# Performance work log

Hardware: AMD Instinct MI355X
Metric: run time of the kernel (lower is better)

Reference implementation:

```python
import jax, jax.numpy as jnp
from jax import lax

D_MODEL = 1024
BATCH = 8
SEQ = 2048
DEPTH = 4
DEC_BATCH = 128
DEC_SEQ = 8
PAST_LEN = 16384

A_WIDTH = D_MODEL // 2
A_HEAD = 64
A_HEADS = A_WIDTH // A_HEAD
A_W_RANK = 64
A_A_RANK = 64
A_G_RANK = 128
A_COLS = 3 * A_WIDTH + A_W_RANK + A_A_RANK + A_G_RANK
GN_EPS = 64e-5
B_WIDTH = D_MODEL // 2
POOL_WINDOWS = (2, 4, 8, 16)
B_GROUPS = len(POOL_WINDOWS)
B_GROUP = B_WIDTH // B_GROUPS
POOL_BUF = max(POOL_WINDOWS) - 1
B_COLS = B_WIDTH
C_WIDTH = D_MODEL // 2
C_HEAD = 128
C_HEADS = C_WIDTH // C_HEAD
CONV_W = 4
CHUNK = 64
C_COLS = 4 * C_WIDTH + 2 * C_HEADS
N_MEM = 256
M_HEADS = 4
M_HEAD = 64
M_WIDTH = M_HEADS * M_HEAD
M_COLS = M_WIDTH
N_BRANCH = 4
G_COLS = N_BRANCH * D_MODEL
N_IN = A_COLS + B_COLS + C_COLS + M_COLS + G_COLS
BR_WIDTH = A_WIDTH + B_WIDTH + C_WIDTH + M_WIDTH
D_FF = 2 * D_MODEL
ALPHA = (2.0 * DEPTH) ** 0.25
BETA = (8.0 * DEPTH) ** -0.25
LN_EPS = 1e-5
F32 = jnp.float32


def layer_norm(x, g, b):
    xf = x.astype(F32)
    mu = jnp.mean(xf, axis=-1, keepdims=True)
    var = jnp.mean(jnp.square(xf - mu), axis=-1, keepdims=True)
    return ((xf - mu) * lax.rsqrt(var + LN_EPS) * g.astype(F32) + b.astype(F32)).astype(x.dtype)


def l2_normalize(x):
    xf = x.astype(F32)
    return xf * lax.rsqrt(jnp.sum(xf * xf, axis=-1, keepdims=True) + 1e-12)


def swiglu(x, w_in, w_out):
    gate, up = jnp.split(x @ w_in, 2, axis=-1)
    return (jax.nn.silu(gate) * up) @ w_out


def rwkv7_branch(pa, shift_prev, s0, mu, w0, w_up, a0, a_up, g_up, k_k, k_a, r_k, gn_w, gn_b):
    bsz, seq, _ = pa.shape
    prev = jnp.concatenate([shift_prev[:, None, :], pa[:, :-1]], axis=1)
    xm = pa + (prev - pa) * mu
    r, k, v, xw, xa, xg = jnp.split(
        xm, [A_WIDTH, 2 * A_WIDTH, 3 * A_WIDTH, 3 * A_WIDTH + A_W_RANK, 3 * A_WIDTH + A_W_RANK + A_A_RANK], axis=-1)
    z = (w0 + jnp.tanh(xw) @ w_up).astype(F32)
    decay = jnp.exp(-jnp.exp(-jax.nn.softplus(-z) - 0.5))
    a = jax.nn.sigmoid((a0 + xa @ a_up).astype(F32))
    g = jax.nn.sigmoid(xg) @ g_up
    heads = lambda t: t.astype(F32).reshape(bsz, seq, A_HEADS, A_HEAD)
    kk = l2_normalize(heads(k * k_k))
    k = heads(k * (1.0 + (a - 1.0) * k_a))
    r, v, decay, a = heads(r), heads(v), heads(decay), heads(a)

    def step(s, inp):
        r_t, w_t, k_t, v_t, kk_t, a_t = inp
        sa = jnp.einsum('bhvk,bhk->bhv', s, kk_t)
        s = (s * w_t[:, :, None, :] - sa[..., None] * (kk_t * a_t)[:, :, None, :]
             + v_t[..., None] * k_t[:, :, None, :])
        return s, jnp.einsum('bhvk,bhk->bhv', s, r_t)

    xs = tuple(jnp.moveaxis(t, 1, 0) for t in (r, decay, k, v, kk, a))
    s_new, y = lax.scan(step, s0.astype(F32), xs)
    y = jnp.moveaxis(y, 0, 1)
    mean = jnp.mean(y, axis=-1, keepdims=True)
    var = jnp.mean(jnp.square(y - mean), axis=-1, keepdims=True)
    y = ((y - mean) * lax.rsqrt(var + GN_EPS)).reshape(bsz, seq, A_WIDTH) * gn_w + gn_b
    bonus = jnp.sum(r * k * r_k.astype(F32), axis=-1, keepdims=True) * v
    out = (y + bonus.reshape(bsz, seq, A_WIDTH)) * g
    return out.astype(pa.dtype), pa[:, -1], s_new.astype(s0.dtype)


def pool_branch(pb, buf, pool_w, pool_scale, pos0):
    bsz, seq, _ = pb.shape
    ext = jnp.concatenate([buf, pb], axis=1)
    cs = jnp.pad(jnp.cumsum(ext.astype(F32), axis=1), ((0, 0), (1, 0), (0, 0)))
    t = jnp.arange(seq)
    means = []
    for j, w in enumerate(POOL_WINDOWS):
        sl = slice(j * B_GROUP, (j + 1) * B_GROUP)
        hi = cs[:, POOL_BUF + 1:POOL_BUF + 1 + seq, sl]
        lo = cs[:, POOL_BUF + 1 - w:POOL_BUF + 1 - w + seq, sl]
        count = jnp.minimum(pos0 + t + 1, w).astype(F32)[None, :, None]
        means.append((hi - lo) / count)
    pooled = jnp.concatenate(means, axis=-1) - pb.astype(F32)
    out = jnp.einsum('blgc,gcd->blgd', pooled.reshape(bsz, seq, B_GROUPS, B_GROUP), pool_w.astype(F32))
    out = out.reshape(bsz, seq, B_WIDTH) * pool_scale
    return out.astype(pb.dtype), ext[:, -POOL_BUF:]


def gated_delta_chunked(q, k, v, beta, g, s0):
    bsz, seq, nh, dk = q.shape
    pad = (-seq) % CHUNK
    n = (seq + pad) // CHUNK

    def to_blocks(t):
        t = jnp.pad(t.astype(F32), [(0, 0), (0, pad)] + [(0, 0)] * (t.ndim - 2))
        t = t.reshape((bsz, n, CHUNK) + t.shape[2:])
        return jnp.moveaxis(t, (1, 3), (0, 2))

    qb, kb, vb, bb, gb = to_blocks(q), to_blocks(k), to_blocks(v), to_blocks(beta), to_blocks(g)
    cum = jnp.cumsum(gb, axis=-1)
    incl = jnp.tril(jnp.ones((CHUNK, CHUNK), dtype=bool))
    strict = jnp.tril(jnp.ones((CHUNK, CHUNK), dtype=bool), -1)
    diff = cum[..., :, None] - cum[..., None, :]
    decay = jnp.where(incl, jnp.exp(jnp.where(incl, diff, 0.0)), 0.0)
    k_beta = kb * bb[..., None]
    lmat = jnp.where(strict, jnp.einsum('nbhcd,nbhsd->nbhcs', k_beta, kb) * decay, 0.0)
    eye = jnp.eye(CHUNK, dtype=F32)
    tmat = lax.linalg.triangular_solve(eye + lmat, jnp.broadcast_to(eye, lmat.shape),
                                       left_side=True, lower=True, unit_diagonal=True)
    u = tmat @ (vb * bb[..., None])
    w = tmat @ (k_beta * jnp.exp(cum)[..., None])
    aqk = jnp.einsum('nbhcd,nbhsd->nbhcs', qb, kb) * decay
    g_last = cum[..., -1]
    k_dec = kb * jnp.exp(g_last[..., None] - cum)[..., None]
    q_dec = qb * jnp.exp(cum)[..., None]

    def step(s, inp):
        u_i, w_i, a_i, qd_i, kd_i, gl_i = inp
        v_new = u_i - w_i @ s
        o = qd_i @ s + a_i @ v_new
        s = s * jnp.exp(gl_i)[..., None, None] + jnp.einsum('bhcd,bhce->bhde', kd_i, v_new)
        return s, o

    s_new, o = lax.scan(step, s0, (u, w, aqk, q_dec, k_dec, g_last))
    o = jnp.moveaxis(o, (0, 2), (1, 3)).reshape(bsz, n * CHUNK, nh, vb.shape[-1])[:, :seq]
    return o, s_new


def delta_branch(pc, conv_buf, s0, conv_w, a_log, dt_bias, norm_w):
    bsz, seq, _ = pc.shape
    qkv, zg, b, a = jnp.split(pc, [3 * C_WIDTH, 4 * C_WIDTH, 4 * C_WIDTH + C_HEADS], axis=-1)
    ext = jnp.concatenate([conv_buf, qkv], axis=1)
    conv = ext[:, 0:seq] * conv_w[0]
    for j in range(1, CONV_W):
        conv = conv + ext[:, j:j + seq] * conv_w[j]
    q, k, v = jnp.split(jax.nn.silu(conv), 3, axis=-1)
    heads = lambda t: t.reshape(bsz, seq, C_HEADS, C_HEAD)
    q = l2_normalize(heads(q)) * C_HEAD ** -0.5
    k = l2_normalize(heads(k))
    v = heads(v).astype(F32)
    beta = jax.nn.sigmoid(b.astype(F32))
    g = -jnp.exp(a_log.astype(F32)) * jax.nn.softplus(a.astype(F32) + dt_bias)
    o, s_new = gated_delta_chunked(q, k, v, beta, g, s0.astype(F32))
    o = o * lax.rsqrt(jnp.mean(o * o, axis=-1, keepdims=True) + 1e-6) * norm_w
    o = o * jax.nn.silu(heads(zg).astype(F32))
    return o.reshape(bsz, seq, C_WIDTH).astype(pc.dtype), ext[:, -(CONV_W - 1):], s_new.astype(s0.dtype)


def memory_attention(pm, mem_k, mem_v):
    bsz, seq, _ = pm.shape
    q = pm.reshape(bsz, seq, M_HEADS, M_HEAD)
    s = jnp.einsum('blhd,bmhd->bhlm', q, mem_k).astype(F32) * M_HEAD ** -0.5
    p = jax.nn.softmax(s, axis=-1)
    o = jnp.einsum('bhlm,bmhd->blhd', p.astype(mem_v.dtype), mem_v)
    return o.reshape(bsz, seq, M_WIDTH)


def token_mixing(h, mem_k, mem_v, shift, s_rwkv, pool_buf, conv_buf, s_delta, p, pos0):
    bsz, seq, _ = h.shape
    proj = h @ p['w_in']
    pa, pb, pc, pm, pg = jnp.split(
        proj, [A_COLS, A_COLS + B_COLS, A_COLS + B_COLS + C_COLS, A_COLS + B_COLS + C_COLS + M_COLS], axis=-1)
    oa, shift_new, s_rwkv_new = rwkv7_branch(
        pa, shift, s_rwkv, p['rwkv_mu'], p['rwkv_w0'], p['rwkv_w_up'], p['rwkv_a0'], p['rwkv_a_up'],
        p['rwkv_g_up'], p['rwkv_k_k'], p['rwkv_k_a'], p['rwkv_r_k'], p['rwkv_gn_w'], p['rwkv_gn_b'])
    ob, pool_new = pool_branch(pb, pool_buf, p['pool_w'], p['pool_scale'], pos0)
    oc, conv_new, s_delta_new = delta_branch(
        pc, conv_buf, s_delta, p['delta_conv_w'], p['delta_a_log'], p['delta_dt_bias'], p['delta_norm_w'])
    om = memory_attention(pm, mem_k, mem_v)
    gates = jax.nn.sigmoid(pg.reshape(bsz, seq, N_BRANCH, D_MODEL).astype(F32)).astype(h.dtype)
    wb = p['w_branch']
    bounds = (0, A_WIDTH, A_WIDTH + B_WIDTH, A_WIDTH + B_WIDTH + C_WIDTH, BR_WIDTH)
    merged = None
    for i, o in enumerate((oa, ob, oc, om)):
        term = gates[:, :, i] * (o @ wb[bounds[i]:bounds[i + 1]])
        merged = term if merged is None else merged + term
    return merged @ p['w_out'], (shift_new, s_rwkv_new, pool_new, conv_new, s_delta_new)


def run_trunk(x, mem_k, mem_v, shift, s_rwkv, pool_buf, conv_buf, s_delta, params, pos0):
    new = []
    for l in range(DEPTH):
        p = params[l]
        x = layer_norm(ALPHA * x + 0.5 * swiglu(x, p['ffn1_w_in'], p['ffn1_w_out']), p['ln_g'][0], p['ln_b'][0])
        mix, st = token_mixing(x, mem_k[l], mem_v[l], shift[l], s_rwkv[l], pool_buf[l], conv_buf[l],
                               s_delta[l], p, pos0)
        x = layer_norm(ALPHA * x + mix, p['ln_g'][1], p['ln_b'][1])
        x = layer_norm(ALPHA * x + 0.5 * swiglu(x, p['ffn2_w_in'], p['ffn2_w_out']), p['ln_g'][2], p['ln_b'][2])
        new.append(st)
    shift_n, rwkv_n, pool_n, conv_n, delta_n = [jnp.stack([st[i] for st in new]) for i in range(5)]
    return x, shift_n, rwkv_n, pool_n, conv_n, delta_n


def setup_inputs(seed: int = 0) -> dict:
    key = jax.random.key(seed)
    keys = iter(jax.random.split(key, 64))
# ... rest of the reference not shown
```

## Files before the change

### kernel.hip

```cpp
#include <hip/hip_runtime.h>
#include <hip/hip_cooperative_groups.h>
#include <stdint.h>
#include <cstdio>
namespace cg = cooperative_groups;

typedef unsigned short bf16_t;
typedef short bf16x8 __attribute__((ext_vector_type(8)));
typedef float f32x4 __attribute__((ext_vector_type(4)));
typedef unsigned u32x4 __attribute__((ext_vector_type(4)));

#ifndef MULTI_LAUNCH
#define MULTI_LAUNCH 0
#endif

constexpr int NTOK = 17408;
constexpr int TPROMPT = 16384;
constexpr int PW = 4736;
constexpr int PB = 1792, PC = 2304, PM = 4352, PBA = 4608;
constexpr float ALPHA = 1.6817928305074292f;
constexpr int NPH_LAYER = 13;
constexpr int NPHASES = 1 + 4 * NPH_LAYER;

constexpr size_t O_YP = 0;
constexpr size_t O_YS = O_YP + (size_t)8 * 2048 * 1024;
// ... 47 lines not shown
constexpr size_t OFF_DK = OFF_DQ + al((size_t)NTOK * 512 * 2);
constexpr size_t OFF_DV = OFF_DK + al((size_t)NTOK * 512 * 2);
constexpr size_t OFF_DSC = OFF_DV + al((size_t)NTOK * 512 * 2);
constexpr size_t OFF_BAR = OFF_DSC + al((size_t)NTOK * 4 * 2 * 4);
constexpr size_t OFF_CNT = OFF_BAR + al((size_t)3456 * 4);
constexpr size_t OFF_SZ = OFF_CNT + 1024;
constexpr size_t OFF_G = OFF_SZ + al((size_t)NTOK * 512 * 2);
constexpr size_t WS_TOTAL = OFF_G + al((size_t)NTOK * 4096 * 2);

struct Params { const float* in[37]; float* out; unsigned char* ws; };
typedef const __attribute__((address_space(4))) Params* KP;

enum { I_XP = 0, I_XS, I_MEMP, I_CMK, I_CMV, I_SRWKV, I_SSHIFT, I_SPOOL, I_SDELTA, I_SCONV, I_WIN, I_MU, I_W0, I_WUP, I_A0,
       I_AUP, I_GUP, I_KK, I_KA, I_RK, I_GNW, I_GNB, I_POOLW, I_POOLS, I_CONVW, I_ALOG, I_DTB, I_NORMW, I_WKV, I_WBR,
       I_WOUT, I_F1I, I_F1O, I_F2I, I_F2O, I_LNG, I_LNB };

__device__ __forceinline__ float bf2f(bf16_t h) { return __uint_as_float(((unsigned)h) << 16); }
__device__ __forceinline__ bf16_t f2bf(float f) { unsigned u = __float_as_uint(f); u += 0x7fffu + ((u >> 16) & 1u); return (bf16_t)(u >> 16); }
typedef float f32x2_ __attribute__((ext_vector_type(2)));
typedef __bf16 bf16x2_ __attribute__((ext_vector_type(2)));
__device__ __forceinline__ unsigned pack2(float a, float b) {
    const f32x2_ v = {a, b};
    const bf16x2_ r = __builtin_convertvector(v, bf16x2_);
    return __builtin_bit_cast(unsigned, r);
}
__device__ __forceinline__ float lo2f(unsigned u) { return __uint_as_float(u << 16); }
__device__ __forceinline__ float hi2f(unsigned u) { return __uint_as_float(u & 0xffff0000u); }
__device__ __forceinline__ float sigmoid_(float x) { return __builtin_amdgcn_rcpf(1.f + __expf(-x)); }
__device__ __forceinline__ float silu_(float x) { return x * __builtin_amdgcn_rcpf(1.f + __expf(-x)); }
__device__ __forceinline__ float softplus_(float x) { return fmaxf(x, 0.f) + __logf(1.f + __expf(-fabsf(x))); }
__device__ __forceinline__ float tanh_(float x) { return 1.f - 2.f * __builtin_amdgcn_rcpf(1.f + __expf(2.f * x)); }

__device__ __forceinline__ int tidx() { int t = threadIdx.x; asm volatile("" : "+v"(t)); return t; }
template <int CTRL> __device__ __forceinline__ float dpp_mov(float v) {
    return __int_as_float(__builtin_amdgcn_update_dpp(0, __float_as_int(v), CTRL, 0xf, 0xf, true));
}
__device__ __forceinline__ float red16(float v) {
    v += dpp_mov<0xB1>(v);
    v += dpp_mov<0x4E>(v);
    v += dpp_mov<0x141>(v);
    v += dpp_mov<0x140>(v);
    return v;
}
__device__ __forceinline__ float wave_sum(float v) {
    v = red16(v);
    v += __shfl_xor(v, 16);
    v += __shfl_xor(v, 32);
    return v;
}

__device__ __forceinline__ int mapcol(int kind, int n) {
    if (kind == 0) return n;
    if (kind == 1) return (n & 1) * 2048 + (n >> 1);
    if (kind == 2) { if (n < 4352) return n; if (n < 4608) return n + 8; if (n < 4616) return n - 256; return -1; }
    return n + 4616;
}
__device__ __forceinline__ void conv_job(const float* __restrict__ src, int ld, int K, bf16_t* dst, int Ndst, int kind, float* tile) {
    const int tid_ = tidx();
    const int tilesK = K >> 6, ntiles = tilesK * (Ndst >> 6);
    const int tx = tid_ & 63, ty = tid_ >> 6;
    const int tx2 = tid_ & 31, ty2 = tid_ >> 5;
    float r[16];
    int t = blockIdx.x;
    if (t < ntiles) {
        const int tk = t % tilesK, tn = t / tilesK, k0 = tk << 6, n0 = tn << 6;
        const int sc = mapcol(kind, n0 + tx);
#pragma unroll
        for (int i = 0; i < 16; ++i) r[i] = sc >= 0 ? src[(size_t)(k0 + ty + 4 * i) * ld + sc] : 0.f;
    }
    for (; t < ntiles; t += gridDim.x) {
        const int tk = t % tilesK, tn = t / tilesK, k0 = tk << 6, n0 = tn << 6;
#pragma unroll
        for (int i = 0; i < 16; ++i) tile[(ty + 4 * i) * 65 + tx] = r[i];
        __syncthreads();
        const int tnext = t + gridDim.x;
        if (tnext < ntiles) {
            const int tk2 = tnext % tilesK, tn2 = tnext / tilesK, k2 = tk2 << 6, n2 = tn2 << 6;
            const int sc = mapcol(kind, n2 + tx);
#pragma unroll
            for (int i = 0; i < 16; ++i) r[i] = sc >= 0 ? src[(size_t)(k2 + ty + 4 * i) * ld + sc] : 0.f;
        }
#pragma unroll
        for (int i = 0; i < 8; ++i) {
            const int nn = ty2 + 8 * i;
            *(unsigned*)(dst + (size_t)(n0 + nn) * K + k0 + 2 * tx2) = pack2(tile[(2 * tx2) * 65 + nn], tile[(2 * tx2 + 1) * 65 + nn]);
        }
        __syncthreads();
    }
}
__device__ __forceinline__ void convert_layer_weights(KP p, int l, float* tile) {
    unsigned char* ws = p->ws;
    conv_job(p->in[I_F1I] + (size_t)l * 1024 * 4096, 4096, 1024, (bf16_t*)(ws + OFF_WF1I), 4096, 1, tile);
    conv_job(p->in[I_F1O] + (size_t)l * 2048 * 1024, 1024, 2048, (bf16_t*)(ws + OFF_WF1O), 1024, 0, tile);
    conv_job(p->in[I_F2I] + (size_t)l * 1024 * 4096, 4096, 1024, (bf16_t*)(ws + OFF_WF2I), 4096, 1, tile);
    conv_job(p->in[I_F2O] + (size_t)l * 2048 * 1024, 1024, 2048, (bf16_t*)(ws + OFF_WF2O), 1024, 0, tile);
    conv_job(p->in[I_WIN] + (size_t)l * 1024 * 8712, 8712, 1024, (bf16_t*)(ws + OFF_WP), PW, 2, tile);
    conv_job(p->in[I_WIN] + (size_t)l * 1024 * 8712, 8712, 1024, (bf16_t*)(ws + OFF_WG), 4096, 3, tile);
    conv_job(p->in[I_WBR] + (size_t)l * 1792 * 1024, 1024, 1792, (bf16_t*)(ws + OFF_WB), 1024, 0, tile);
    conv_job(p->in[I_WOUT] + (size_t)l * 1024 * 1024, 1024, 1024, (bf16_t*)(ws + OFF_WO), 1024, 0, tile);
    for (int g = 0; g < 4; ++g)
        conv_job(p->in[I_POOLW] + (size_t)(l * 4 + g) * 16384, 128, 128, (bf16_t*)(ws + OFF_POOLT) + g * 16384, 128, 0, tile);
    conv_job(p->in[I_WUP] + (size_t)l * 64 * 512, 512, 64, (bf16_t*)(ws + OFF_WUP), 512, 0, tile);
    conv_job(p->in[I_AUP] + (size_t)l * 64 * 512, 512, 64, (bf16_t*)(ws + OFF_AUP), 512, 0, tile);
    conv_job(p->in[I_GUP] + (size_t)l * 128 * 512, 512, 128, (bf16_t*)(ws + OFF_GUP), 512, 0, tile);
}

__device__ __forceinline__ void phase_init(KP p, float* tile) {
    const int tid_ = tidx();
    unsigned char* ws = p->ws;
    for (int l = 0; l < 4; ++l)
        conv_job(p->in[I_WKV] + (size_t)l * 1024 * 512, 512, 1024, (bf16_t*)(ws + OFF_WKV) + (size_t)l * 512 * 1024, 512, 0, tile);
    const size_t gt = (size_t)blockIdx.x * 256 + tid_, gs = (size_t)gridDim.x * 256;
    {
        float4* X = (float4*)p->out; uint2* xb = (uint2*)(ws + OFF_XB);
        const float4* xp = (const float4*)p->in[I_XP]; const float4* xs = (const float4*)p->in[I_XS];
        const size_t np4 = (size_t)TPROMPT * 256, n4 = (size_t)NTOK * 256;
        for (size_t i0 = gt; i0 < n4; i0 += 4 * gs) {
            float4 v[4];
#pragma unroll
            for (int u = 0; u < 4; ++u) { const size_t i = i0 + u * gs; if (i < n4) v[u] = i < np4 ? xp[i] : xs[i - np4]; }
#pragma unroll
            for (int u = 0; u < 4; ++u) { const size_t i = i0 + u * gs; if (i < n4) { X[i] = v[u]; xb[i] = make_uint2(pack2(v[u].x, v[u].y), pack2(v[u].z, v[u].w)); } }
        }
    }
    {
        const float4* mp = (const float4*)p->in[I_MEMP]; uint2* mb = (uint2*)(ws + OFF_MEMB);
        for (size_t i = gt; i < (size_t)2048 * 256; i += gs) { float4 v = mp[i]; mb[i] = make_uint2(pack2(v.x, v.y), pack2(v.z, v.w)); }
    }
}

constexpr int LDT = 80;
__device__ __forceinline__ void lds_barrier() {
    asm volatile("s_waitcnt lgkmcnt(0)" ::: "memory");
    __builtin_amdgcn_s_barrier();
    asm volatile("" ::: "memory");
}
template <int NT>
__device__ __forceinline__ void gemm_compute(f32x4 (&acc)[4][NT], const bf16_t* sA, const bf16_t* sB, int wr, int wc, int fr, int fq) {
#pragma unroll
    for (int ks = 0; ks < 2; ++ks) {
        bf16x8 a[4], b[NT];
#pragma unroll
        for (int mt = 0; mt < 4; ++mt) a[mt] = *(const bf16x8*)(sA + (wr * 64 + mt * 16 + fr) * LDT + ks * 32 + fq * 8);
#pragma unroll
        for (int nt = 0; nt < NT; ++nt) b[nt] = *(const bf16x8*)(sB + (wc * 16 * NT + nt * 16 + fr) * LDT + ks * 32 + fq * 8);
        __builtin_amdgcn_s_setprio(1);
#pragma unroll
        for (int mt = 0; mt < 4; ++mt)
#pragma unroll
            for (int nt = 0; nt < NT; ++nt)
                acc[mt][nt] = __builtin_amdgcn_mfma_f32_16x16x32_bf16(b[nt], a[mt], acc[mt][nt], 0, 0, 0);
        __builtin_amdgcn_s_setprio(0);
    }
}
template <int NT>
__device__ __forceinline__ void gemm_tile(f32x4 (&acc)[4][NT], const bf16_t* A, int lda, const bf16_t* B, int ldb, int K, bf16_t* sm) {
    const int tid_ = tidx();
    bf16_t* sA = sm; bf16_t* sB = sm + 128 * LDT;
    const int tid = tid_, lane = tid & 63, wid = tid >> 6, wr = wid >> 1, wc = wid & 1;
    const int fr = lane & 15, fq = lane >> 4;
    const int lrow = tid >> 3, lkc = tid & 7;
    const bf16_t* ga = A + (size_t)lrow * lda + lkc * 8;
    const bf16_t* gb = B + (size_t)lrow * ldb + lkc * 8;
    int sbrow[NT];
    const int sbase = (lrow % NT) * 16 + lrow / NT;
#pragma unroll
    for (int i = 0; i < NT; ++i) sbrow[i] = sbase + (NT == 4 ? (i >> 1) * 64 + (i & 1) * 8 : i * 32);
    u32x4 ra0[4], rb0[NT];
#pragma unroll
    for (int i = 0; i < 4; ++i) ra0[i] = *(const u32x4*)(ga + (size_t)(32 * i) * lda);
#pragma unroll
    for (int i = 0; i < NT; ++i) rb0[i] = *(const u32x4*)(gb + (size_t)(32 * i) * ldb);
    const int nk = K >> 6;
    for (int kt = 0; kt < nk; ++kt) {
        lds_barrier();
#pragma unroll
        for (int i = 0; i < 4; ++i) *(u32x4*)(sA + (lrow + 32 * i) * LDT + lkc * 8) = ra0[i];
#pragma unroll
        for (int i = 0; i < NT; ++i) *(u32x4*)(sB + sbrow[i] * LDT + lkc * 8) = rb0[i];
        lds_barrier();
        if (kt + 1 < nk) {
            ga += 64; gb += 64;
#pragma unroll
            for (int i = 0; i < 4; ++i) ra0[i] = *(const u32x4*)(ga + (size_t)(32 * i) * lda);
#pragma unroll
            for (int i = 0; i < NT; ++i) rb0[i] = *(const u32x4*)(gb + (size_t)(32 * i) * ldb);
        }
        __builtin_amdgcn_sched_barrier(0);
        gemm_compute<NT>(acc, sA, sB, wr, wc, fr, fq);
        __builtin_amdgcn_sched_barrier(0);
    }
}
template <int NT> __device__ __forceinline__ void zero_acc(f32x4 (&acc)[4][NT]) {
#pragma unroll
    for (int mt = 0; mt < 4; ++mt)
#pragma unroll
        for (int nt = 0; nt < NT; ++nt) acc[mt][nt] = (f32x4){0.f, 0.f, 0.f, 0.f};
}

template <int NT>
// ... 1 lines not shown
#pragma unroll
    for (int e = 0; e < 4 * NT; ++e) v[e] = acc[mt][e % NT][e / NT];
}
__device__ __forceinline__ void phase_ffn_in(const bf16_t* xb, const bf16_t* W, bf16_t* H, bf16_t* sm) {
    const int tid_ = tidx();
    const int lane = tid_ & 63, wid = tid_ >> 6, wr = wid >> 1, wc = wid & 1, fr = lane & 15, fq = lane >> 4;
    for (int t = blockIdx.x; t < 136 * 32; t += gridDim.x) {
        const int tm = t >> 5, tn = t & 31;
        f32x4 acc[4][4]; zero_acc<4>(acc);
        gemm_tile<4>(acc, xb + (size_t)tm * 128 * 1024, 1024, W + (size_t)tn * 128 * 1024, 1024, 1024, sm);
#pragma unroll
        for (int mt = 0; mt < 4; ++mt) {
            const int row = tm * 128 + wr * 64 + mt * 16 + fr;
            const int hc = tn * 64 + wc * 32 + fq * 8;
            float v[16]; gather_cols<4>(acc, mt, v);
            u32x4 o;
#pragma unroll
            for (int q = 0; q < 4; ++q) o[q] = pack2(silu_(v[4 * q]) * v[4 * q + 1], silu_(v[4 * q + 2]) * v[4 * q + 3]);
            *(u32x4*)(H + (size_t)row * 2048 + hc) = o;
        }
    }
}
template <int NT>
__device__ __forceinline__ void resid_tile(int tm, int col0, const bf16_t* A, int lda, int K, const bf16_t* W, const float* X, float* Y, float scale, bf16_t* sm) {
    const int tid_ = tidx();
    const int lane = tid_ & 63, wid = tid_ >> 6, wr = wid >> 1, wc = wid & 1, fr = lane & 15, fq = lane >> 4;
    f32x4 acc[4][NT]; zero_acc<NT>(acc);
    gemm_tile<NT>(acc, A + (size_t)tm * 128 * lda, lda, W + (size_t)col0 * K, K, K, sm);
#pragma unroll
    for (int mt = 0; mt < 4; ++mt) {
        const int row = tm * 128 + wr * 64 + mt * 16 + fr;
        const int cbase = col0 + wc * 16 * NT + fq * 4 * NT;
        const size_t o = (size_t)row * 1024 + cbase;
#pragma unroll
        for (int q = 0; q < NT; ++q) {
            const float4 xv = *(const float4*)(X + o + 4 * q);
            *(float4*)(Y + o + 4 * q) = make_float4(ALPHA * xv.x + scale * acc[mt][(4 * q) % NT][(4 * q) / NT], ALPHA * xv.y + scale * acc[mt][(4 * q + 1) % NT][(4 * q + 1) / NT],
                                                    ALPHA * xv.z + scale * acc[mt][(4 * q + 2) % NT][(4 * q + 2) / NT], ALPHA * xv.w + scale * acc[mt][(4 * q + 3) % NT][(4 * q + 3) / NT]);
        }
    }
}
__device__ __forceinline__ void phase_gemm_resid(const bf16_t* A, int lda, int K, const bf16_t* W, const float* X, float* Y, float scale, bf16_t* sm) {
    const int G = gridDim.x, NTILES = 136 * 8;
    const int nfull = (NTILES / G) * G;
    for (int t = blockIdx.x; t < nfull; t += G) resid_tile<4>(t >> 3, (t & 7) * 128, A, lda, K, W, X, Y, scale, sm);
    for (int u = blockIdx.x; u < 2 * (NTILES - nfull); u += G) {
        const int t = nfull + (u >> 1);
        resid_tile<2>(t >> 3, (t & 7) * 128 + (u & 1) * 64, A, lda, K, W, X, Y, scale, sm);
    }
}
__device__ __forceinline__ void phase_proj(const bf16_t* xb, const bf16_t* W, bf16_t* P, bf16_t* sm) {
    const int tid_ = tidx();
    const int lane = tid_ & 63, wid = tid_ >> 6, wr = wid >> 1, wc = wid & 1, fr = lane & 15, fq = lane >> 4;
    for (int t = blockIdx.x; t < 136 * 37; t += gridDim.x) {
        const int tm = t / 37, tn = t % 37;
        f32x4 acc[4][4]; zero_acc<4>(acc);
        gemm_tile<4>(acc, xb + (size_t)tm * 128 * 1024, 1024, W + (size_t)tn * 128 * 1024, 1024, 1024, sm);
#pragma unroll
        for (int mt = 0; mt < 4; ++mt) {
            const int row = tm * 128 + wr * 64 + mt * 16 + fr;
            const int cbase = tn * 128 + wc * 64 + fq * 16;
            float v[16]; gather_cols<4>(acc, mt, v);
            u32x4 o0, o1;
#pragma unroll
            for (int q = 0; q < 4; ++q) { o0[q] = pack2(v[2 * q], v[2 * q + 1]); o1[q] = pack2(v[8 + 2 * q], v[8 + 2 * q + 1]); }
            *(u32x4*)(P + (size_t)row * PW + cbase) = o0;
            *(u32x4*)(P + (size_t)row * PW + cbase + 8) = o1;
        }
    }
}
__device__ __forceinline__ void phase_memkv(KP p, bf16_t* sm) {
    const int tid_ = tidx();
    const int lane = tid_ & 63, wid = tid_ >> 6, wr = wid >> 1, wc = wid & 1, fr = lane & 15, fq = lane >> 4;
    const bf16_t* memb = (const bf16_t*)(p->ws + OFF_MEMB);
    const bf16_t* wkv = (const bf16_t*)(p->ws + OFF_WKV);
    bf16_t* Kp = (bf16_t*)(p->ws + OFF_KP); bf16_t* Vtp = (bf16_t*)(p->ws + OFF_VTP);
    for (int t = blockIdx.x; t < 4 * 16 * 4; t += gridDim.x) {
        const int l = t >> 6, tm = (t >> 2) & 15, tn = t & 3;
        f32x4 acc[4][4]; zero_acc<4>(acc);
        gemm_tile<4>(acc, memb + (size_t)tm * 128 * 1024, 1024, wkv + ((size_t)l * 512 + tn * 128) * 1024, 1024, 1024, sm);
#pragma unroll
        for (int mt = 0; mt < 4; ++mt) {
            const int row = tm * 128 + wr * 64 + mt * 16 + fr;
            const int cbase = tn * 128 + wc * 64 + fq * 16;
            float v[16]; gather_cols<4>(acc, mt, v);
            const int b = row >> 8, key = row & 255;
            const int c2 = cbase & 255, h = c2 >> 6, d0 = c2 & 63;
            float* dst = p->out + (tn < 2 ? O_PMK : O_PMV) + ((size_t)l * 2048 + row) * 256 + c2;
#pragma unroll
            for (int q = 0; q < 4; ++q) *(float4*)(dst + 4 * q) = make_float4(v[4 * q], v[4 * q + 1], v[4 * q + 2], v[4 * q + 3]);
            const size_t hb = ((size_t)((l * 8 + b) * 4 + h)) * 16384;
            if (tn < 2) {
                u32x4 o0, o1;
#pragma unroll
                for (int q = 0; q < 4; ++q) { o0[q] = pack2(v[2 * q], v[2 * q + 1]); o1[q] = pack2(v[8 + 2 * q], v[8 + 2 * q + 1]); }
                *(u32x4*)(Kp + hb + key * 64 + d0) = o0;
                *(u32x4*)(Kp + hb + key * 64 + d0 + 8) = o1;
            } else {
                bf16_t* vt = Vtp + hb + (size_t)d0 * 256 + key;
#pragma unroll
                for (int e = 0; e < 16; ++e) vt[e * 256] = f2bf(v[e]);
            }
        }
    }
}
__device__ __forceinline__ void gate_tile(int t, const bf16_t* xb, const bf16_t* Wg, bf16_t* G, bf16_t* sm) {
    const int tid_ = tidx();
    const int lane = tid_ & 63, wid = tid_ >> 6, wr = wid >> 1, wc = wid & 1, fr = lane & 15, fq = lane >> 4;
    const int tm = t >> 5, tn = t & 31;
    f32x4 acc[4][4]; zero_acc<4>(acc);
    gemm_tile<4>(acc, xb + (size_t)tm * 128 * 1024, 1024, Wg + (size_t)tn * 128 * 1024, 1024, 1024, sm);
#pragma unroll
    for (int mt = 0; mt < 4; ++mt) {
        const int row = tm * 128 + wr * 64 + mt * 16 + fr;
        const int cbase = tn * 128 + wc * 64 + fq * 16;
        float v[16]; gather_cols<4>(acc, mt, v);
        u32x4 o0, o1;
#pragma unroll
        for (int q = 0; q < 4; ++q) {
            o0[q] = pack2(sigmoid_(v[2 * q]), sigmoid_(v[2 * q + 1]));
            o1[q] = pack2(sigmoid_(v[8 + 2 * q]), sigmoid_(v[8 + 2 * q + 1]));
        }
        *(u32x4*)(G + (size_t)row * 4096 + cbase) = o0;
        *(u32x4*)(G + (size_t)row * 4096 + cbase + 8) = o1;
    }
}
__device__ __forceinline__ void phase_merge(const bf16_t* G, const bf16_t* BO, const bf16_t* Wb, bf16_t* M, bf16_t* sm) {
    const int tid_ = tidx();
    const int lane = tid_ & 63, wid = tid_ >> 6, wr = wid >> 1, wc = wid & 1, fr = lane & 15, fq = lane >> 4;
    for (int t = blockIdx.x; t < 136 * 16; t += gridDim.x) {
        const int tm = t >> 4, tn = t & 15;
        const int cbase = tn * 64 + wc * 32 + fq * 8;
        f32x4 accm[4][2]; zero_acc<2>(accm);
#pragma unroll 1
// ... 26 lines not shown
__device__ __forceinline__ void pool_gemm_tile(int t, const bf16_t* pooled, const bf16_t* PoolT, const float* pscale, bf16_t* BO, bf16_t* sm) {
    const int tid_ = tidx();
    const int lane = tid_ & 63, wid = tid_ >> 6, wr = wid >> 1, wc = wid & 1, fr = lane & 15, fq = lane >> 4;
    const int tm = t >> 2, g = t & 3;
    f32x4 acc[4][4]; zero_acc<4>(acc);
    gemm_tile<4>(acc, pooled + (size_t)tm * 128 * 512 + g * 128, 512, PoolT + g * 16384, 128, 128, sm);
    const int cbase = g * 128 + wc * 64 + fq * 16;
    float ps[16];
#pragma unroll
    for (int q = 0; q < 4; ++q) { const float4 s4 = *(const float4*)(pscale + cbase + 4 * q); ps[4 * q] = s4.x; ps[4 * q + 1] = s4.y; ps[4 * q + 2] = s4.z; ps[4 * q + 3] = s4.w; }
#pragma unroll
    for (int mt = 0; mt < 4; ++mt) {
        const int row = tm * 128 + wr * 64 + mt * 16 + fr;
        float v[16]; gather_cols<4>(acc, mt, v);
        u32x4 o0, o1;
#pragma unroll
        for (int q = 0; q < 4; ++q) {
            o0[q] = pack2(v[2 * q] * ps[2 * q], v[2 * q + 1] * ps[2 * q + 1]);
            o1[q] = pack2(v[8 + 2 * q] * ps[8 + 2 * q], v[8 + 2 * q + 1] * ps[8 + 2 * q + 1]);
        }
        *(u32x4*)(BO + (size_t)row * 1792 + 512 + cbase) = o0;
        *(u32x4*)(BO + (size_t)row * 1792 + 512 + cbase + 8) = o1;
    }
}

__device__ __forceinline__ void phase_ln(const float* Y, float* X, bf16_t* xb, const float* g, const float* b) {
    const int tid_ = tidx();
    const int lane = tid_ & 63, wid = tid_ >> 6;
    const int stride = gridDim.x * 4;
    int row = blockIdx.x * 4 + wid;
    float4 v[4], vn[4];
    if (row < NTOK) {
#pragma unroll
        for (int i = 0; i < 4; ++i) v[i] = ((const float4*)(Y + (size_t)row * 1024))[lane + 64 * i];
    }
    float4 gg[4], bb[4];
#pragma unroll
    for (int i = 0; i < 4; ++i) { gg[i] = ((const float4*)g)[lane + 64 * i]; bb[i] = ((const float4*)b)[lane + 64 * i]; }
    for (; row < NTOK; row += stride) {
        const int nrow = row + stride;
        if (nrow < NTOK) {
#pragma unroll
            for (int i = 0; i < 4; ++i) vn[i] = ((const float4*)(Y + (size_t)nrow * 1024))[lane + 64 * i];
        }
        float s = 0.f;
#pragma unroll
        for (int i = 0; i < 4; ++i) s += v[i].x + v[i].y + v[i].z + v[i].w;
        const float mean = wave_sum(s) * (1.f / 1024.f);
        float q = 0.f;
#pragma unroll
        for (int i = 0; i < 4; ++i) {
            v[i].x -= mean; v[i].y -= mean; v[i].z -= mean; v[i].w -= mean;
            q += v[i].x * v[i].x + v[i].y * v[i].y + v[i].z * v[i].z + v[i].w * v[i].w;
        }
        const float rstd = rsqrtf(wave_sum(q) * (1.f / 1024.f) + 1e-5f);
#pragma unroll
        for (int i = 0; i < 4; ++i) {
            const int c4 = lane + 64 * i;
            float4 o;
            o.x = v[i].x * rstd * gg[i].x + bb[i].x; o.y = v[i].y * rstd * gg[i].y + bb[i].y;
            o.z = v[i].z * rstd * gg[i].z + bb[i].z; o.w = v[i].w * rstd * gg[i].w + bb[i].w;
            ((float4*)(X + (size_t)row * 1024))[c4] = o;
            ((uint2*)(xb + (size_t)row * 1024))[c4] = make_uint2(pack2(o.x, o.y), pack2(o.z, o.w));
        }
#pragma unroll
        for (int i = 0; i < 4; ++i) v[i] = vn[i];
    }
}

__device__ __forceinline__ void conv_sample_kv(KP p, int l) {
    const int tid_ = tidx();
    const size_t gt = (size_t)blockIdx.x * 256 + tid_, gs = (size_t)gridDim.x * 256;
    const float* ck = p->in[I_CMK] + (size_t)l * 128 * 256 * 256;
    const float* cv = p->in[I_CMV] + (size_t)l * 128 * 256 * 256;
    bf16_t* Ks = (bf16_t*)(p->ws + OFF_KS); bf16_t* Vts = (bf16_t*)(p->ws + OFF_VTS);
    for (size_t i0 = gt; i0 < (size_t)128 * 256 * 64; i0 += 4 * gs) {
        float4 v[4];
#pragma unroll
        for (int u = 0; u < 4; ++u) { const size_t i = i0 + u * gs; if (i < (size_t)128 * 256 * 64) v[u] = ((const float4*)ck)[i]; }
#pragma unroll
        for (int u = 0; u < 4; ++u) {
            const size_t i = i0 + u * gs;
            if (i < (size_t)128 * 256 * 64) {
                const int d4 = i & 15, h = (i >> 4) & 3, key = (i >> 6) & 255, b = (int)(i >> 14);
                *(uint2*)(Ks + ((size_t)(b * 4 + h) * 256 + key) * 64 + d4 * 4) = make_uint2(pack2(v[u].x, v[u].y), pack2(v[u].z, v[u].w));
            }
        }
    }
    for (size_t i0 = gt; i0 < (size_t)128 * 64 * 256; i0 += 4 * gs) {
        float v[4][4];
#pragma unroll
        for (int u = 0; u < 4; ++u) {
            const size_t i = i0 + u * gs;
            if (i < (size_t)128 * 64 * 256) {
                const int d = i & 63, h = (i >> 6) & 3, kq = (i >> 8) & 63, b = (int)(i >> 14);
#pragma unroll
                for (int j = 0; j < 4; ++j) v[u][j] = cv[((size_t)(b * 256 + kq * 4 + j) * 4 + h) * 64 + d];
            }
        }
#pragma unroll
        for (int u = 0; u < 4; ++u) {
            const size_t i = i0 + u * gs;
            if (i < (size_t)128 * 64 * 256) {
                const int d = i & 63, h = (i >> 6) & 3, kq = (i >> 8) & 63, b = (int)(i >> 14);
                *(uint2*)(Vts + ((size_t)(b * 4 + h) * 64 + d) * 256 + kq * 4) = make_uint2(pack2(v[u][0], v[u][1]), pack2(v[u][2], v[u][3]));
            }
        }
    }
}

__device__ __forceinline__ void attn_task(const bf16_t* P, int rowbase, int nvalid, const bf16_t* Kb, const bf16_t* Vt, bf16_t* BO, int h) {
    const int tid_ = tidx();
    const int lane = tid_ & 63, fr = lane & 15, fq = lane >> 4;
    const int qrow = rowbase + (fr < nvalid ? fr : nvalid - 1);
    const bf16_t* qp = P + (size_t)qrow * PW + PM + h * 64 + fq * 8;
    const bf16x8 qb0 = *(const bf16x8*)qp, qb1 = *(const bf16x8*)(qp + 32);
    f32x4 s[16];
#pragma unroll
    for (int mt = 0; mt < 16; ++mt) {
        const bf16_t* kp = Kb + (mt * 16 + fr) * 64 + fq * 8;
        const bf16x8 a0 = *(const bf16x8*)kp, a1 = *(const bf16x8*)(kp + 32);
        f32x4 z = {0.f, 0.f, 0.f, 0.f};
        z = __builtin_amdgcn_mfma_f32_16x16x32_bf16(a0, qb0, z, 0, 0, 0);
        s[mt] = __builtin_amdgcn_mfma_f32_16x16x32_bf16(a1, qb1, z, 0, 0, 0);
    }
    float mx = -3.0e38f;
#pragma unroll
    for (int mt = 0; mt < 16; ++mt)
#pragma unroll
        for (int j = 0; j < 4; ++j) { s[mt][j] *= 0.125f; mx = fmaxf(mx, s[mt][j]); }
// ... 80 lines not shown
        for (int ks = 0; ks < 4; ++ks)
            g = __builtin_amdgcn_mfma_f32_16x16x32_bf16(*(const bf16x8*)(GupT + n * 128 + ks * 32 + fq * 8), af[4 + ks], g, 0, 0, 0);
        ag[nt] = g;
    }
    float* Rw = (float*)(p->ws + OFF_RW);
    bf16_t* Rkk = (bf16_t*)(p->ws + OFF_RKK); bf16_t* Rka = (bf16_t*)(p->ws + OFF_RKA); bf16_t* Rkp = (bf16_t*)(p->ws + OFF_RKP);
    bf16_t* Rr = (bf16_t*)(p->ws + OFF_RR); bf16_t* Rv = (bf16_t*)(p->ws + OFF_RV); bf16_t* Rg = (bf16_t*)(p->ws + OFF_RG);
    float* Rc = (float*)(p->ws + OFF_RC);
    const int R = row0 + fr;
    bool first; int sb = 0;
    if (!samp) first = (R & 2047) == 0; else { const int rs = R - TPROMPT; first = (rs & 7) == 0; sb = rs >> 3; }
    const int cb = h * 64 + fq * 16;
    float x3[3][16];
#pragma unroll
    for (int q = 0; q < 3; ++q) {
        const int col = q * 512 + cb;
        const u32x4 c0 = *(const u32x4*)(P + (size_t)R * PW + col), c1 = *(const u32x4*)(P + (size_t)R * PW + col + 8);
        const u32x4 p0 = *(const u32x4*)(P + (size_t)(R > 0 ? R - 1 : 0) * PW + col), p1 = *(const u32x4*)(P + (size_t)(R > 0 ? R - 1 : 0) * PW + col + 8);
#pragma unroll
        for (int e4 = 0; e4 < 4; ++e4) {
            const float4 su = *(const float4*)(shs + (size_t)sb * 1792 + col + e4 * 4);
            const float4 m4 = *(const float4*)(mu + col + e4 * 4);
            const float sv[4] = {su.x, su.y, su.z, su.w}, mm[4] = {m4.x, m4.y, m4.z, m4.w};
#pragma unroll
            for (int k = 0; k < 4; ++k) {
                const int e = e4 * 4 + k;
                const unsigned cu = e < 8 ? c0[e >> 1] : c1[(e - 8) >> 1], pu = e < 8 ? p0[e >> 1] : p1[(e - 8) >> 1];
                const float cv = (e & 1) ? hi2f(cu) : lo2f(cu), pp = (e & 1) ? hi2f(pu) : lo2f(pu);
                const float prev = first ? (samp ? sv[k] : 0.f) : pp;
                x3[q][e] = cv + (prev - cv) * mm[k];
            }
        }
    }
    float kkv[16], av[16];
    float ss = 0.f, bon = 0.f;
    const size_t o = (size_t)R * 512 + cb;
#pragma unroll
    for (int e4 = 0; e4 < 4; ++e4) {
        const float4 w04 = *(const float4*)(p->in[I_W0] + l * 512 + cb + e4 * 4), a04 = *(const float4*)(p->in[I_A0] + l * 512 + cb + e4 * 4);
        const float4 kk4 = *(const float4*)(p->in[I_KK] + l * 512 + cb + e4 * 4), ka4 = *(const float4*)(p->in[I_KA] + l * 512 + cb + e4 * 4);
        const float4 rk4 = *(const float4*)(p->in[I_RK] + l * 512 + cb + e4 * 4);
        const float w0v[4] = {w04.x, w04.y, w04.z, w04.w}, a0v[4] = {a04.x, a04.y, a04.z, a04.w};
        const float kkp[4] = {kk4.x, kk4.y, kk4.z, kk4.w}, kap[4] = {ka4.x, ka4.y, ka4.z, ka4.w}, rkp[4] = {rk4.x, rk4.y, rk4.z, rk4.w};
        float wd[4], kp[4];
#pragma unroll
        for (int k = 0; k < 4; ++k) {
            const int e = e4 * 4 + k;
            const float z = w0v[k] + az[k][e4];
            wd[k] = __expf(-__expf(-softplus_(-z) - 0.5f));
            const float a = sigmoid_(a0v[k] + aa[k][e4]);
            const float kx = x3[1][e];
            kkv[e] = kx * kkp[k];
            kp[k] = kx * (1.f + (a - 1.f) * kap[k]);
            av[e] = a;
            ss += kkv[e] * kkv[e];
            bon += x3[0][e] * kp[k] * rkp[k];
        }
        *(float4*)(Rw + o + e4 * 4) = make_float4(wd[0], wd[1], wd[2], wd[3]);
        *(uint2*)(Rkp + o + e4 * 4) = make_uint2(pack2(kp[0], kp[1]), pack2(kp[2], kp[3]));
        *(uint2*)(Rr + o + e4 * 4) = make_uint2(pack2(x3[0][e4 * 4], x3[0][e4 * 4 + 1]), pack2(x3[0][e4 * 4 + 2], x3[0][e4 * 4 + 3]));
        *(uint2*)(Rv + o + e4 * 4) = make_uint2(pack2(x3[2][e4 * 4], x3[2][e4 * 4 + 1]), pack2(x3[2][e4 * 4 + 2], x3[2][e4 * 4 + 3]));
        *(uint2*)(Rg + o + e4 * 4) = make_uint2(pack2(ag[0][e4], ag[1][e4]), pack2(ag[2][e4], ag[3][e4]));
    }
    ss += __shfl_xor(ss, 16); ss += __shfl_xor(ss, 32);
    bon += __shfl_xor(bon, 16); bon += __shfl_xor(bon, 32);
    const float inv = rsqrtf(ss + 1e-12f);
#pragma unroll
    for (int hf = 0; hf < 2; ++hf) {
        u32x4 vkk, vka;
#pragma unroll
        for (int k = 0; k < 4; ++k) {
            const int e = hf * 8 + k * 2;
            const float k0 = kkv[e] * inv, k1 = kkv[e + 1] * inv;
            vkk[k] = pack2(k0, k1); vka[k] = pack2(k0 * av[e], k1 * av[e + 1]);
        }
        *(u32x4*)(Rkk + o + hf * 8) = vkk; *(u32x4*)(Rka + o + hf * 8) = vka;
    }
    if (fq == 0) Rc[(size_t)R * 8 + h] = bon;
    __syncthreads();
}

__device__ __forceinline__ void delta_prep_row(KP p, int l, int R) {
    const int tid_ = tidx();
    const int lane = tid_ & 63;
    const bf16_t* P = (const bf16_t*)(p->ws + OFF_P);
    bf16_t* Dq = (bf16_t*)(p->ws + OFF_DQ); bf16_t* Dk = (bf16_t*)(p->ws + OFF_DK); bf16_t* Dv = (bf16_t*)(p->ws + OFF_DV);
    float* Dsc = (float*)(p->ws + OFF_DSC);
    int t, seq0, sb = 0; bool samp = R >= TPROMPT;
    if (!samp) { t = R & 2047; seq0 = R - t; } else { const int rs = R - TPROMPT; t = rs & 7; sb = rs >> 3; seq0 = R - t; }
    const float* cbuf = p->in[I_SCONV] + (size_t)(l * 128 + sb) * 3 * 1536;
    const float* cw = p->in[I_CONVW] + (size_t)l * 4 * 1536;
    const bool edge = samp || t < 3;
#pragma unroll 1
    for (int sg = 0; sg < 3; ++sg) {
        float va[4][2];
        if (!edge) {
#pragma unroll
            for (int s4 = 0; s4 < 4; ++s4) {
                const int c = (sg * 4 + s4) * 128 + lane * 2;
                unsigned u[4]; float2 w[4];
#pragma unroll
                for (int j = 0; j < 4; ++j) {
                    u[j] = *(const unsigned*)(P + (size_t)(R - 3 + j) * PW + PC + c);
                    w[j] = *(const float2*)(cw + (size_t)j * 1536 + c);
                }
                float a0 = 0.f, a1 = 0.f;
#pragma unroll
                for (int j = 0; j < 4; ++j) { a0 += lo2f(u[j]) * w[j].x; a1 += hi2f(u[j]) * w[j].y; }
                va[s4][0] = silu_(a0); va[s4][1] = silu_(a1);
// ... 621 lines not shown
        if ((++sp & 255u) == 0u) { if (xb_ld(&bar[XB_TMO])) break; if (sp > XB_SPIN_CAP) { atomicAdd(&bar[XB_TMO], 1u); break; } }
    }
    nloc = mine > 0u ? mine : 1u; nx = cnt > 0u ? cnt : 1u;
}
__device__ __forceinline__ void xcd_barrier(const XcdBarrier& b) {
    asm volatile("s_waitcnt vmcnt(0)" ::: "memory");
    __syncthreads();
    if (threadIdx.x == 0) {
        unsigned* bar = b.bar;
        __builtin_amdgcn_s_waitcnt(0);
        unsigned nloc = b.st[0], nx = b.st[1];
        if (nloc == 0u) { xcd_barrier_complete(bar, b.x, nloc, nx); b.st[0] = nloc; b.st[1] = nx; }
        const unsigned old = xb_add(&bar[XB_XSUB(b.x)], 1u);
        const unsigned gen = old / nloc;
        if (old + 1u == (gen + 1u) * nloc) {
            __builtin_amdgcn_fence(__ATOMIC_RELEASE, "agent");
            asm volatile("s_waitcnt vmcnt(0)" ::: "memory");
            const unsigned og = xb_add(&bar[XB_TOP], 1u);
            const unsigned tg = og / nx;
            if (og + 1u == (tg + 1u) * nx) xb_add(&bar[XB_TOPGEN], 1u);
            else XB_SPIN(xb_ld(&bar[XB_TOPGEN]) == tg, bar);
            __builtin_amdgcn_fence(__ATOMIC_ACQUIRE, "agent");
            xb_add(&bar[XB_XGEN(b.x)], 1u);
            asm volatile("s_waitcnt vmcnt(0)" ::: "memory");
        } else {
            XB_SPIN(xb_ld(&bar[XB_XGEN(b.x)]) == gen, bar);
            __builtin_amdgcn_fence(__ATOMIC_ACQUIRE, "agent");
            asm volatile("s_waitcnt vmcnt(0)" ::: "memory");
        }
    }
    __syncthreads();
}

__global__ void __launch_bounds__(256, 3) mega(Params p, int ph_lo, int ph_hi) {
    __shared__ __attribute__((aligned(16))) unsigned char smem[45056];
    __shared__ uint4 xb_words;
    cg::grid_group grid = cg::this_grid();
    if (threadIdx.x == 0) xb_words = make_uint4(0u, 0u, 0u, 0u);
    __syncthreads();
    KP kp0 = (KP)__builtin_amdgcn_kernarg_segment_ptr();
    XcdBarrier xb = xcd_barrier_post((unsigned*)(kp0->ws + OFF_BAR), (volatile LAS unsigned*)&xb_words);
    if (ph_hi > 100000) grid.sync();
    for (int ph = ph_lo; ph < ph_hi; ++ph) {
#ifdef REPEAT_MASK
        const int nrep = (ph > 0 && ((REPEAT_MASK >> ((ph - 1) % NPH_LAYER)) & 1)) ? 2 : 1;
        for (int rep = 0; rep < nrep; ++rep)
#endif
        { KP kq = kp0; asm volatile("" : "+s"(kq)); run_phase(kq, ph, smem); }
        if (ph + 1 < ph_hi) xcd_barrier(xb);
    }
}

extern "C" void kernel_launch(void* const* d_in, const int* in_sizes, int n_in, void* d_out, int out_size, void* d_ws, size_t ws_size,
                              hipStream_t stream) {
    Params p{};
    for (int i = 0; i < 37; ++i) p.in[i] = (const float*)d_in[i];
    p.out = (float*)d_out; p.ws = (unsigned char*)d_ws;
    static int grid_blocks = 0;
    if (!grid_blocks) {
        int dev = 0, cus = 0, per_cu = 0;
        hipGetDevice(&dev);
        hipDeviceGetAttribute(&cus, hipDeviceAttributeMultiprocessorCount, dev);
        hipOccupancyMaxActiveBlocksPerMultiprocessor(&per_cu, mega, 256, 0);
        if (per_cu > 3) per_cu = 3;
        if (per_cu < 1) per_cu = 1;
        grid_blocks = cus * per_cu;
    }
    if (ws_size < WS_TOTAL) { fprintf(stderr, "workspace too small\n"); return; }
    (void)hipMemsetAsync((unsigned char*)d_ws + OFF_BAR, 0, (OFF_CNT - OFF_BAR) + 1024, stream);
#if MULTI_LAUNCH
    for (int ph = 0; ph < NPHASES; ++ph) {
        int lo = ph, hi = ph + 1;
        hipLaunchKernelGGL(mega, dim3(grid_blocks), dim3(256), 0, stream, p, lo, hi);
    }
#else
    int lo = 0, hi = NPHASES;
    void* args[] = {&p, &lo, &hi};
    hipError_t e = hipLaunchCooperativeKernel((void*)mega, dim3(grid_blocks), dim3(256), args, 0, stream);
    if (e != hipSuccess) fprintf(stderr, "cooperative launch failed: %s (grid %d)\n", hipGetErrorString(e), grid_blocks);
#endif
}
```

Baseline: 9.156 ms.

## Use nontemporal loads, restructure epilogue stores, and drop occupancy to two blocks per CU

Adds nontemporal load helpers and uses them for streamed reads: weight conversion, input copy, layernorm rows and memory cache copies. It also rewrites the residual GEMM epilogue to gather columns first, changes the B-tile shared-memory row mapping, and restructures the RWKV preprocessing stores into packed 16-byte writes. The mem K/V epilogue becomes scalar per-element stores. Launch bounds and the grid size go from three to two blocks per CU, which allows more registers per thread but gives fewer blocks for the cooperative grid.

```diff
diff --git a/kernel.hip b/kernel.hip
--- a/kernel.hip
+++ b/kernel.hip
@@ -103,6 +103,8 @@
 __device__ __forceinline__ float tanh_(float x) { return 1.f - 2.f * __builtin_amdgcn_rcpf(1.f + __expf(2.f * x)); }
 
 __device__ __forceinline__ int tidx() { int t = threadIdx.x; asm volatile("" : "+v"(t)); return t; }
+__device__ __forceinline__ float ldnt(const float* p) { return __builtin_nontemporal_load(p); }
+__device__ __forceinline__ float4 ldnt4(const float* p) { const f32x4 v = __builtin_nontemporal_load((const f32x4*)p); return make_float4(v[0], v[1], v[2], v[3]); }
 template <int CTRL> __device__ __forceinline__ float dpp_mov(float v) {
     return __int_as_float(__builtin_amdgcn_update_dpp(0, __float_as_int(v), CTRL, 0xf, 0xf, true));
 }
@@ -137,7 +139,7 @@
         const int tk = t % tilesK, tn = t / tilesK, k0 = tk << 6, n0 = tn << 6;
         const int sc = mapcol(kind, n0 + tx);
 #pragma unroll
-        for (int i = 0; i < 16; ++i) r[i] = sc >= 0 ? src[(size_t)(k0 + ty + 4 * i) * ld + sc] : 0.f;
+        for (int i = 0; i < 16; ++i) r[i] = sc >= 0 ? ldnt(src + (size_t)(k0 + ty + 4 * i) * ld + sc) : 0.f;
     }
     for (; t < ntiles; t += gridDim.x) {
         const int tk = t % tilesK, tn = t / tilesK, k0 = tk << 6, n0 = tn << 6;
@@ -149,7 +151,7 @@
             const int tk2 = tnext % tilesK, tn2 = tnext / tilesK, k2 = tk2 << 6, n2 = tn2 << 6;
             const int sc = mapcol(kind, n2 + tx);
 #pragma unroll
-            for (int i = 0; i < 16; ++i) r[i] = sc >= 0 ? src[(size_t)(k2 + ty + 4 * i) * ld + sc] : 0.f;
+            for (int i = 0; i < 16; ++i) r[i] = sc >= 0 ? ldnt(src + (size_t)(k2 + ty + 4 * i) * ld + sc) : 0.f;
         }
 #pragma unroll
         for (int i = 0; i < 8; ++i) {
@@ -189,7 +191,7 @@
         for (size_t i0 = gt; i0 < n4; i0 += 4 * gs) {
             float4 v[4];
 #pragma unroll
-            for (int u = 0; u < 4; ++u) { const size_t i = i0 + u * gs; if (i < n4) v[u] = i < np4 ? xp[i] : xs[i - np4]; }
+            for (int u = 0; u < 4; ++u) { const size_t i = i0 + u * gs; if (i < n4) v[u] = i < np4 ? ldnt4((const float*)(xp + i)) : ldnt4((const float*)(xs + (i - np4))); }
 #pragma unroll
             for (int u = 0; u < 4; ++u) { const size_t i = i0 + u * gs; if (i < n4) { X[i] = v[u]; xb[i] = make_uint2(pack2(v[u].x, v[u].y), pack2(v[u].z, v[u].w)); } }
         }
@@ -234,9 +236,8 @@
     const bf16_t* ga = A + (size_t)lrow * lda + lkc * 8;
     const bf16_t* gb = B + (size_t)lrow * ldb + lkc * 8;
     int sbrow[NT];
-    const int sbase = (lrow % NT) * 16 + lrow / NT;
-#pragma unroll
-    for (int i = 0; i < NT; ++i) sbrow[i] = sbase + (NT == 4 ? (i >> 1) * 64 + (i & 1) * 8 : i * 32);
+#pragma unroll
+    for (int i = 0; i < NT; ++i) { const int g = lrow + 32 * i, W_ = 16 * NT, rem = g % W_; sbrow[i] = (g / W_) * W_ + (rem % NT) * 16 + rem / NT; }
     u32x4 ra0[4], rb0[NT];
 #pragma unroll
     for (int i = 0; i < 4; ++i) ra0[i] = *(const u32x4*)(ga + (size_t)(32 * i) * lda);
@@ -304,12 +305,14 @@
         const int row = tm * 128 + wr * 64 + mt * 16 + fr;
         const int cbase = col0 + wc * 16 * NT + fq * 4 * NT;
         const size_t o = (size_t)row * 1024 + cbase;
-#pragma unroll
-        for (int q = 0; q < NT; ++q) {
-            const float4 xv = *(const float4*)(X + o + 4 * q);
-            *(float4*)(Y + o + 4 * q) = make_float4(ALPHA * xv.x + scale * acc[mt][(4 * q) % NT][(4 * q) / NT], ALPHA * xv.y + scale * acc[mt][(4 * q + 1) % NT][(4 * q + 1) / NT],
-                                                    ALPHA * xv.z + scale * acc[mt][(4 * q + 2) % NT][(4 * q + 2) / NT], ALPHA * xv.w + scale * acc[mt][(4 * q + 3) % NT][(4 * q + 3) / NT]);
-        }
+        float v[4 * NT]; gather_cols<NT>(acc, mt, v);
+        float4 xv[NT];
+#pragma unroll
+        for (int q = 0; q < NT; ++q) xv[q] = *(const float4*)(X + o + 4 * q);
+#pragma unroll
+        for (int q = 0; q < NT; ++q)
+            *(float4*)(Y + o + 4 * q) = make_float4(ALPHA * xv[q].x + scale * v[4 * q], ALPHA * xv[q].y + scale * v[4 * q + 1],
+                                                    ALPHA * xv[q].z + scale * v[4 * q + 2], ALPHA * xv[q].w + scale * v[4 * q + 3]);
     }
 }
 __device__ __forceinline__ void phase_gemm_resid(const bf16_t* A, int lda, int K, const bf16_t* W, const float* X, float* Y, float scale, bf16_t* sm) {
@@ -357,21 +360,19 @@
             const int cbase = tn * 128 + wc * 64 + fq * 16;
             float v[16]; gather_cols<4>(acc, mt, v);
             const int b = row >> 8, key = row & 255;
-            const int c2 = cbase & 255, h = c2 >> 6, d0 = c2 & 63;
-            float* dst = p->out + (tn < 2 ? O_PMK : O_PMV) + ((size_t)l * 2048 + row) * 256 + c2;
-#pragma unroll
-            for (int q = 0; q < 4; ++q) *(float4*)(dst + 4 * q) = make_float4(v[4 * q], v[4 * q + 1], v[4 * q + 2], v[4 * q + 3]);
-            const size_t hb = ((size_t)((l * 8 + b) * 4 + h)) * 16384;
-            if (tn < 2) {
-                u32x4 o0, o1;
-#pragma unroll
-                for (int q = 0; q < 4; ++q) { o0[q] = pack2(v[2 * q], v[2 * q + 1]); o1[q] = pack2(v[8 + 2 * q], v[8 + 2 * q + 1]); }
-                *(u32x4*)(Kp + hb + key * 64 + d0) = o0;
-                *(u32x4*)(Kp + hb + key * 64 + d0 + 8) = o1;
-            } else {
-                bf16_t* vt = Vtp + hb + (size_t)d0 * 256 + key;
-#pragma unroll
-                for (int e = 0; e < 16; ++e) vt[e * 256] = f2bf(v[e]);
+#pragma unroll
+            for (int e = 0; e < 16; ++e) {
+                const int col = cbase + e;
+                if (col < 256) {
+                    p->out[O_PMK + ((size_t)l * 2048 + row) * 256 + col] = v[e];
+                    const int h = col >> 6, d = col & 63;
+                    Kp[((size_t)((l * 8 + b) * 4 + h)) * 16384 + key * 64 + d] = f2bf(v[e]);
+                } else {
+                    const int c2 = col - 256;
+                    p->out[O_PMV + ((size_t)l * 2048 + row) * 256 + c2] = v[e];
+                    const int h = c2 >> 6, d = c2 & 63;
+                    Vtp[((size_t)((l * 8 + b) * 4 + h)) * 16384 + d * 256 + key] = f2bf(v[e]);
+                }
             }
         }
     }
@@ -464,7 +465,7 @@
     float4 v[4], vn[4];
     if (row < NTOK) {
 #pragma unroll
-        for (int i = 0; i < 4; ++i) v[i] = ((const float4*)(Y + (size_t)row * 1024))[lane + 64 * i];
+        for (int i = 0; i < 4; ++i) v[i] = ldnt4(Y + (size_t)row * 1024 + (lane + 64 * i) * 4);
     }
     float4 gg[4], bb[4];
 #pragma unroll
@@ -473,7 +474,7 @@
         const int nrow = row + stride;
         if (nrow < NTOK) {
 #pragma unroll
-            for (int i = 0; i < 4; ++i) vn[i] = ((const float4*)(Y + (size_t)nrow * 1024))[lane + 64 * i];
+            for (int i = 0; i < 4; ++i) vn[i] = ldnt4(Y + (size_t)nrow * 1024 + (lane + 64 * i) * 4);
         }
         float s = 0.f;
 #pragma unroll
@@ -509,7 +510,7 @@
     for (size_t i0 = gt; i0 < (size_t)128 * 256 * 64; i0 += 4 * gs) {
         float4 v[4];
 #pragma unroll
-        for (int u = 0; u < 4; ++u) { const size_t i = i0 + u * gs; if (i < (size_t)128 * 256 * 64) v[u] = ((const float4*)ck)[i]; }
+        for (int u = 0; u < 4; ++u) { const size_t i = i0 + u * gs; if (i < (size_t)128 * 256 * 64) v[u] = ldnt4(ck + i * 4); }
 #pragma unroll
         for (int u = 0; u < 4; ++u) {
             const size_t i = i0 + u * gs;
@@ -527,7 +528,7 @@
             if (i < (size_t)128 * 64 * 256) {
                 const int d = i & 63, h = (i >> 6) & 3, kq = (i >> 8) & 63, b = (int)(i >> 14);
 #pragma unroll
-                for (int j = 0; j < 4; ++j) v[u][j] = cv[((size_t)(b * 256 + kq * 4 + j) * 4 + h) * 64 + d];
+                for (int j = 0; j < 4; ++j) v[u][j] = ldnt(cv + ((size_t)(b * 256 + kq * 4 + j) * 4 + h) * 64 + d);
             }
         }
 #pragma unroll
@@ -674,9 +675,8 @@
             }
         }
     }
-    float kkv[16], av[16];
+    float wd[16], kp[16], kkv[16], av[16], gv[16];
     float ss = 0.f, bon = 0.f;
-    const size_t o = (size_t)R * 512 + cb;
 #pragma unroll
     for (int e4 = 0; e4 < 4; ++e4) {
         const float4 w04 = *(const float4*)(p->in[I_W0] + l * 512 + cb + e4 * 4), a04 = *(const float4*)(p->in[I_A0] + l * 512 + cb + e4 * 4);
@@ -684,39 +684,38 @@
         const float4 rk4 = *(const float4*)(p->in[I_RK] + l * 512 + cb + e4 * 4);
         const float w0v[4] = {w04.x, w04.y, w04.z, w04.w}, a0v[4] = {a04.x, a04.y, a04.z, a04.w};
         const float kkp[4] = {kk4.x, kk4.y, kk4.z, kk4.w}, kap[4] = {ka4.x, ka4.y, ka4.z, ka4.w}, rkp[4] = {rk4.x, rk4.y, rk4.z, rk4.w};
-        float wd[4], kp[4];
 #pragma unroll
         for (int k = 0; k < 4; ++k) {
             const int e = e4 * 4 + k;
             const float z = w0v[k] + az[k][e4];
-            wd[k] = __expf(-__expf(-softplus_(-z) - 0.5f));
+            wd[e] = __expf(-__expf(-softplus_(-z) - 0.5f));
             const float a = sigmoid_(a0v[k] + aa[k][e4]);
             const float kx = x3[1][e];
             kkv[e] = kx * kkp[k];
-            kp[k] = kx * (1.f + (a - 1.f) * kap[k]);
-            av[e] = a;
+            kp[e] = kx * (1.f + (a - 1.f) * kap[k]);
+            av[e] = a; gv[e] = ag[k][e4];
             ss += kkv[e] * kkv[e];
-            bon += x3[0][e] * kp[k] * rkp[k];
-        }
-        *(float4*)(Rw + o + e4 * 4) = make_float4(wd[0], wd[1], wd[2], wd[3]);
-        *(uint2*)(Rkp + o + e4 * 4) = make_uint2(pack2(kp[0], kp[1]), pack2(kp[2], kp[3]));
-        *(uint2*)(Rr + o + e4 * 4) = make_uint2(pack2(x3[0][e4 * 4], x3[0][e4 * 4 + 1]), pack2(x3[0][e4 * 4 + 2], x3[0][e4 * 4 + 3]));
-        *(uint2*)(Rv + o + e4 * 4) = make_uint2(pack2(x3[2][e4 * 4], x3[2][e4 * 4 + 1]), pack2(x3[2][e4 * 4 + 2], x3[2][e4 * 4 + 3]));
-        *(uint2*)(Rg + o + e4 * 4) = make_uint2(pack2(ag[0][e4], ag[1][e4]), pack2(ag[2][e4], ag[3][e4]));
+            bon += x3[0][e] * kp[e] * rkp[k];
+        }
     }
     ss += __shfl_xor(ss, 16); ss += __shfl_xor(ss, 32);
     bon += __shfl_xor(bon, 16); bon += __shfl_xor(bon, 32);
     const float inv = rsqrtf(ss + 1e-12f);
+    const size_t o = (size_t)R * 512 + cb;
+#pragma unroll
+    for (int e4 = 0; e4 < 4; ++e4) *(float4*)(Rw + o + e4 * 4) = make_float4(wd[e4 * 4], wd[e4 * 4 + 1], wd[e4 * 4 + 2], wd[e4 * 4 + 3]);
 #pragma unroll
     for (int hf = 0; hf < 2; ++hf) {
-        u32x4 vkk, vka;
+        u32x4 vkk, vka, vkp, vr, vv, vg;
 #pragma unroll
         for (int k = 0; k < 4; ++k) {
             const int e = hf * 8 + k * 2;
             const float k0 = kkv[e] * inv, k1 = kkv[e + 1] * inv;
-            vkk[k] = pack2(k0, k1); vka[k] = pack2(k0 * av[e], k1 * av[e + 1]);
-        }
-        *(u32x4*)(Rkk + o + hf * 8) = vkk; *(u32x4*)(Rka + o + hf * 8) = vka;
+            vkk[k] = pack2(k0, k1); vka[k] = pack2(k0 * av[e], k1 * av[e + 1]); vkp[k] = pack2(kp[e], kp[e + 1]);
+            vr[k] = pack2(x3[0][e], x3[0][e + 1]); vv[k] = pack2(x3[2][e], x3[2][e + 1]); vg[k] = pack2(gv[e], gv[e + 1]);
+        }
+        *(u32x4*)(Rkk + o + hf * 8) = vkk; *(u32x4*)(Rka + o + hf * 8) = vka; *(u32x4*)(Rkp + o + hf * 8) = vkp;
+        *(u32x4*)(Rr + o + hf * 8) = vr; *(u32x4*)(Rv + o + hf * 8) = vv; *(u32x4*)(Rg + o + hf * 8) = vg;
     }
     if (fq == 0) Rc[(size_t)R * 8 + h] = bon;
     __syncthreads();
@@ -1404,7 +1403,7 @@
     __syncthreads();
 }
 
-__global__ void __launch_bounds__(256, 3) mega(Params p, int ph_lo, int ph_hi) {
+__global__ void __launch_bounds__(256, 2) mega(Params p, int ph_lo, int ph_hi) {
     __shared__ __attribute__((aligned(16))) unsigned char smem[45056];
     __shared__ uint4 xb_words;
     cg::grid_group grid = cg::this_grid();
@@ -1434,7 +1433,7 @@
         hipGetDevice(&dev);
         hipDeviceGetAttribute(&cus, hipDeviceAttributeMultiprocessorCount, dev);
         hipOccupancyMaxActiveBlocksPerMultiprocessor(&per_cu, mega, 256, 0);
-        if (per_cu > 3) per_cu = 3;
+        if (per_cu > 2) per_cu = 2;
         if (per_cu < 1) per_cu = 1;
         grid_blocks = cus * per_cu;
     }
```

Result: no change. 9.019 ms (-1.5%).
